# Kernel optimization log

Measured on AMD Instinct MI355X. Metric: run time of the kernel, lower is better.

The kernel has to match this reference:

```python
"""One layer of a hybrid autoregressive decoder trunk (parallel gated branches).

Inputs:
  x : (BATCH, SEQ, D_MODEL) residual stream
  p : (DEPTH, BATCH, SEQ, PLE_DIM) per-layer input embeddings
  plus per-layer weights stacked along a leading DEPTH axis.
Output: (BATCH, SEQ, D_MODEL).

Per layer:
  h = RMSNorm(x)
  [q k v | B C u | gate_attn gate_conv] = h @ W_in        (one combined projection)
  y_attn = W_attn_out( StickBreakingAttn(q, k, v) )       (8 heads x 64, strictly causal)
  y_conv = W_conv_out( B * causal_dwconv3( C * u ) )      (512 channels, 8 groups)
  m = sigmoid(gate_attn) * y_attn + sigmoid(gate_conv) * y_conv
  x = x + RMSNorm(m @ W_o)
  x = x + RMSNorm( relu(RMSNorm(x) @ W_up)^2 @ W_down )
  x = x + sigmoid(RMSNorm(x) @ W_pg) * (p[i] @ W_pp)
"""
import jax, jax.numpy as jnp
from jax import lax
import numpy as np

D_MODEL = 1024
BATCH = 4
SEQ = 8192
DEPTH = 1

N_ATTN_HEADS = 8
HEAD_DIM = 64
ATTN_WIDTH = N_ATTN_HEADS * HEAD_DIM
CONV_WIDTH = 512
CONV_K = 3
D_FF = 4 * D_MODEL
PLE_DIM = 256
Q_BLOCK = 128
EPS = 1e-6
SPLIT_SIZES = (ATTN_WIDTH, ATTN_WIDTH, ATTN_WIDTH, CONV_WIDTH, CONV_WIDTH, CONV_WIDTH, D_MODEL, D_MODEL)
SPLIT_POINTS = tuple(int(v) for v in np.cumsum(SPLIT_SIZES)[:-1])
D_IN = sum(SPLIT_SIZES)


def rms_norm(x, g):
    xf = x.astype(jnp.float32)
    var = jnp.mean(xf * xf, axis=-1, keepdims=True)
    return (xf * lax.rsqrt(var + EPS) * g.astype(jnp.float32)).astype(x.dtype)


def stick_breaking_attention(q, k, v):
    b, h, s, dh = q.shape
    nblk = s // Q_BLOCK
    scale = dh ** -0.5
    kf = k.astype(jnp.float32)
    vf = v.astype(jnp.float32)
    q_blocks = q.reshape(b, h, nblk, Q_BLOCK, dh).transpose(2, 0, 1, 3, 4)
    key_pos = jnp.arange(s, dtype=jnp.int32)
    starts = jnp.arange(nblk, dtype=jnp.int32) * Q_BLOCK

    def block(args):
        qb, start = args
        z = jnp.einsum('bhqd,bhkd->bhqk', qb.astype(jnp.float32), kf) * scale
        q_pos = start + jnp.arange(Q_BLOCK, dtype=jnp.int32)
        causal = key_pos[None, :] < q_pos[:, None]
        log_beta = jax.nn.log_sigmoid(z)
        log_keep = jnp.where(causal, log_beta - z, 0.0)
        between = lax.cumsum(log_keep, axis=3, reverse=True) - log_keep
        w = jnp.where(causal, jnp.exp(log_beta + between), 0.0)
        return jnp.einsum('bhqk,bhkd->bhqd', w, vf)

    out = lax.map(block, (q_blocks, starts))
    return out.transpose(1, 2, 0, 3, 4).reshape(b, h, s, dh).astype(q.dtype)


def causal_depthwise_conv(u, w):
    c = u.shape[-1]
    return lax.conv_general_dilated(
        u, w[:, None, :].astype(u.dtype), window_strides=(1,),
        padding=((CONV_K - 1, 0),), dimension_numbers=('NWC', 'WIO', 'NWC'),
        feature_group_count=c)


def setup_inputs(seed: int = 0) -> dict:
    key = jax.random.key(seed)
    ks = jax.random.split(key, 20)
    f32 = jnp.float32

    def nrm(k, shape, fan_in):
        return jax.random.normal(k, shape, f32) * (fan_in ** -0.5)

    def gain(k, shape):
        return jnp.ones(shape, f32) + 0.05 * jax.random.normal(k, shape, f32)

    return {
        'x': jax.random.normal(ks[0], (BATCH, SEQ, D_MODEL), f32),
        'p': jax.random.normal(ks[1], (DEPTH, BATCH, SEQ, PLE_DIM), f32),
        'g_pre_mix': gain(ks[2], (DEPTH, D_MODEL)),
        'w_in': nrm(ks[3], (DEPTH, D_MODEL, D_IN), D_MODEL),
        'b_gate': 0.1 * jax.random.normal(ks[4], (DEPTH, 2 * D_MODEL), f32),
        'w_conv': nrm(ks[5], (DEPTH, CONV_K, CONV_WIDTH), CONV_K),
        'w_attn_out': nrm(ks[6], (DEPTH, ATTN_WIDTH, D_MODEL), ATTN_WIDTH),
        'w_conv_out': nrm(ks[7], (DEPTH, CONV_WIDTH, D_MODEL), CONV_WIDTH),
        'w_o': nrm(ks[8], (DEPTH, D_MODEL, D_MODEL), D_MODEL),
        'g_post_mix': gain(ks[9], (DEPTH, D_MODEL)),
        'g_pre_mlp': gain(ks[10], (DEPTH, D_MODEL)),
        'w_up': nrm(ks[11], (DEPTH, D_MODEL, D_FF), D_MODEL),
        'w_down': nrm(ks[12], (DEPTH, D_FF, D_MODEL), D_FF),
        'g_post_mlp': gain(ks[13], (DEPTH, D_MODEL)),
        'g_ple': gain(ks[14], (DEPTH, D_MODEL)),
        'w_ple_gate': nrm(ks[15], (DEPTH, D_MODEL, D_MODEL), D_MODEL),
        'w_ple_proj': nrm(ks[16], (DEPTH, PLE_DIM, D_MODEL), PLE_DIM),
    }


def reference(x, p, g_pre_mix, w_in, b_gate, w_conv, w_attn_out, w_conv_out, w_o,
              g_post_mix, g_pre_mlp, w_up, w_down, g_post_mlp, g_ple, w_ple_gate, w_ple_proj):
    bsz, seq, _ = x.shape
    for i in range(DEPTH):
        h = rms_norm(x, g_pre_mix[i])
        proj = h @ w_in[i]
        q, k, v, cb, cc, cu, ga, gc = jnp.split(proj, SPLIT_POINTS, axis=-1)

        def heads(t):
            return t.reshape(bsz, seq, N_ATTN_HEADS, HEAD_DIM).transpose(0, 2, 1, 3)

        o = stick_breaking_attention(heads(q), heads(k), heads(v))
        o = o.transpose(0, 2, 1, 3).reshape(bsz, seq, ATTN_WIDTH)
        y_attn = o @ w_attn_out[i]

        y_conv = (cb * causal_depthwise_conv(cc * cu, w_conv[i])) @ w_conv_out[i]

        gates = jax.nn.sigmoid(jnp.concatenate([ga, gc], axis=-1) + b_gate[i])
        gate_attn, gate_conv = jnp.split(gates, 2, axis=-1)
        mixed = (gate_attn * y_attn + gate_conv * y_conv) @ w_o[i]
        x = x + rms_norm(mixed, g_post_mix[i])

        h = rms_norm(x, g_pre_mlp[i])
        f = jnp.square(jax.nn.relu(h @ w_up[i])) @ w_down[i]
        x = x + rms_norm(f, g_post_mlp[i])

        ple_gate = jax.nn.sigmoid(rms_norm(x, g_ple[i]) @ w_ple_gate[i])
        x = x + ple_gate * (p[i] @ w_ple_proj[i])
    return x
```

## Files before the change

kernel.hip:

```cpp
#include <hip/hip_runtime.h>
#include <hip/hip_cooperative_groups.h>
#include <cstdio>
#include <cstdint>
namespace cg = cooperative_groups;
namespace pg8 {
#define PG8_LAS __attribute__((address_space(3)))
typedef unsigned short bf16_t;
typedef short bf16x8 __attribute__((ext_vector_type(8)));
typedef float f32x4 __attribute__((ext_vector_type(4)));
typedef unsigned u32x4 __attribute__((ext_vector_type(4)));
constexpr int BM = 256, BK = 64, HALF = 128, HTB = HALF * BK * 2  , STAGE_BYTES = 8 * HTB, NXCD = 8, WGM = 8;

__host__ __device__ __forceinline__ int lds_byte(int r, int c) { const int st = (r >> 4) * 2 + (c >> 5), rr = r & 15, cc = c & 31, ob = rr * 64 + cc * 2; return st * 1024 + (ob ^ (((ob >> 9) & 1) << 5)); }
__host__ __device__ __forceinline__ void stage_rc(int b, int& R, int& C) { const int st = b / 1024, sb = b % 1024, swz = sb ^ (((sb >> 9) & 1) << 5); R = (st >> 1) * 16 + swz / 64; C = (st & 1) * 32 + (swz % 64) / 2; }
__host__ __device__ __forceinline__ int perm32(int rho) { const int n = rho >> 4, i = rho & 15; return 8 * (i >> 2) + 4 * n + (i & 3); }

struct Unit { int pm, pn; };
struct Gemm { const bf16_t* A; const bf16_t* Bt; int M, N, K; };

struct StaticOrder {
    int nM, nN, nwg, G, c;
    __host__ __device__ void init(int M, int N, int G_, int c_) { nM = M / BM; nN = N / BM; nwg = nM * nN; G = G_; c = c_; }
    __host__ __device__ bool next(int i, Unit& u) const {
        const long L = (long)i * G + c; if (L >= nwg) return false;
// ... 3 lines not shown
    }
    __device__ __forceinline__ void a_ready(const Unit&) const {}
    __device__ __forceinline__ void done(const Unit&) const {}
};

__device__ __forceinline__ unsigned cvt_pk_bf16(float lo, float hi) { unsigned r; asm volatile("v_cvt_pk_bf16_f32 %0, %1, %2" : "=v"(r) : "v"(lo), "v"(hi)); return r; }
typedef float f32x2 __attribute__((ext_vector_type(2)));
typedef __bf16 bf16x2_t __attribute__((ext_vector_type(2)));
__device__ __forceinline__ unsigned pk_bf16(float lo, float hi) { f32x2 v = {lo, hi}; bf16x2_t b = __builtin_convertvector(v, bf16x2_t); return __builtin_bit_cast(unsigned, b); }
__device__ __forceinline__ float bf_lo(unsigned w) { return __uint_as_float(w << 16); }
__device__ __forceinline__ float bf_hi(unsigned w) { return __uint_as_float(w & 0xffff0000u); }
__device__ __forceinline__ float sigmoidf_fast(float x) { return __builtin_amdgcn_rcpf(1.0f + __builtin_amdgcn_exp2f(-1.4426950408889634f * x)); }
__device__ __forceinline__ u32x4 pack8(const f32x4 a, const f32x4 b) { u32x4 w; w.x = pk_bf16(a[0], a[1]); w.y = pk_bf16(a[2], a[3]); w.z = pk_bf16(b[0], b[1]); w.w = pk_bf16(b[2], b[3]); return w; }
__device__ __forceinline__ void unpack8(const u32x4 w, f32x4& a, f32x4& b) { a = (f32x4){bf_lo(w.x), bf_hi(w.x), bf_lo(w.y), bf_hi(w.y)}; b = (f32x4){bf_lo(w.z), bf_hi(w.z), bf_lo(w.w), bf_hi(w.w)}; }

template <class F> struct EpiTile8 {
    static constexpr bool PERM = true, AFTER_DRAIN = false;
    F f;
    __device__ __forceinline__ void operator()(const f32x4 (&acc)[2][2][4][2], const Unit& u, int wr, int wc, int fr, int fq) const {
        const int row0 = u.pm * BM + wr * 64 + fr, col0 = u.pn * BM + wc * 32 + 8 * fq;
#pragma unroll
        for (int ai = 0; ai < 2; ++ai)
#pragma unroll
            for (int m = 0; m < 4; ++m)
#pragma unroll
                for (int bj = 0; bj < 2; ++bj) f(row0 + ai * HALF + m * 16, col0 + bj * HALF, u.pn, acc[ai][bj][m][0], acc[ai][bj][m][1]);
    }
};
struct FProj { bf16_t* O; const float* bgate;
    __device__ __forceinline__ void operator()(int row, int col, int pn, f32x4 v0, f32x4 v1) const {
        if (pn >= 12) { const f32x4 b0 = *(const f32x4*)(bgate + col - 3072), b1 = *(const f32x4*)(bgate + col - 3072 + 4);
#pragma unroll
            for (int i = 0; i < 4; ++i) { v0[i] = sigmoidf_fast(v0[i] + b0[i]); v1[i] = sigmoidf_fast(v1[i] + b1[i]); } }
        *(u32x4*)(O + (size_t)row * 5120 + col) = pack8(v0, v1); } };
struct FMixA { bf16_t* MB; const bf16_t* G;
    __device__ __forceinline__ void operator()(int row, int col, int, f32x4 v0, f32x4 v1) const {
        f32x4 g0, g1; unpack8(*(const u32x4*)(G + (size_t)row * 5120 + col), g0, g1);
        *(u32x4*)(MB + (size_t)row * 1024 + col) = pack8(v0 * g0, v1 * g1); } };
struct FMixC { bf16_t* MB; const bf16_t* G;
    __device__ __forceinline__ void operator()(int row, int col, int, f32x4 v0, f32x4 v1) const {
        f32x4 g0, g1, m0, m1; unpack8(*(const u32x4*)(G + (size_t)row * 5120 + col), g0, g1); unpack8(*(const u32x4*)(MB + (size_t)row * 1024 + col), m0, m1);
        *(u32x4*)(MB + (size_t)row * 1024 + col) = pack8(m0 + v0 * g0, m1 + v1 * g1); } };
template <int ACT  > struct FStore { bf16_t* O; int ldc;
    __device__ __forceinline__ void operator()(int row, int col, int, f32x4 v0, f32x4 v1) const {
        if (ACT == 1) {
#pragma unroll
            for (int i = 0; i < 4; ++i) { const float a = fmaxf(v0[i], 0.f), b = fmaxf(v1[i], 0.f); v0[i] = a * a; v1[i] = b * b; } }
        if (ACT == 2) {
#pragma unroll
            for (int i = 0; i < 4; ++i) { v0[i] = sigmoidf_fast(v0[i]); v1[i] = sigmoidf_fast(v1[i]); } }
        *(u32x4*)(O + (size_t)row * ldc + col) = pack8(v0, v1); } };
struct FFinal { float* out; const bf16_t* GB;
    __device__ __forceinline__ void operator()(int row, int col, int, f32x4 v0, f32x4 v1) const {
        f32x4 g0, g1; unpack8(*(const u32x4*)(GB + (size_t)row * 1024 + col), g0, g1);
        float* p = out + (size_t)row * 1024 + col; const f32x4 x0 = *(const f32x4*)p, x1 = *(const f32x4*)(p + 4);
        *(f32x4*)p = x0 + g0 * v0; *(f32x4*)(p + 4) = x1 + g1 * v1; } };

struct PanelRms {
    unsigned* xbuf;
    unsigned* cnt;
    float eps;
    __device__ __forceinline__ void run(const f32x4 (&v)[2][2][4][2], const Unit& u, int wr, int wc, int fr, int fq, PG8_LAS unsigned char* tb, int wid, int lane) const {
        PG8_LAS float* P = (PG8_LAS float*)tb;
        PG8_LAS float* S = (PG8_LAS float*)(tb + 4096);
#pragma unroll
        for (int ai = 0; ai < 2; ++ai)
#pragma unroll
            for (int m = 0; m < 4; ++m) {
                float s = 0.f;
#pragma unroll
                for (int bj = 0; bj < 2; ++bj)
#pragma unroll
                    for (int n = 0; n < 2; ++n) { const f32x4 x = v[ai][bj][m][n]; s += (x[0] * x[0] + x[1] * x[1]) + (x[2] * x[2] + x[3] * x[3]); }
                s += __shfl_xor(s, 16); s += __shfl_xor(s, 32);
                if (fq == 0) P[(ai * HALF + wr * 64 + m * 16 + fr) * 4 + wc] = s;
            }
        asm volatile("s_waitcnt lgkmcnt(0)" ::: "memory"); __builtin_amdgcn_s_barrier(); asm volatile("" ::: "memory");
        const int row = wid * 32 + (lane & 31);
        if (lane < 32) {
            const f32x4 a = *(const PG8_LAS f32x4*)(P + row * 4);
            __hip_atomic_store(xbuf + ((size_t)(u.pm * BM + row) * 4 + u.pn), __float_as_uint((a[0] + a[1]) + (a[2] + a[3])), __ATOMIC_RELAXED, __HIP_MEMORY_SCOPE_AGENT);
        }
        asm volatile("s_waitcnt vmcnt(0)" ::: "memory");
        if (lane == 0) __hip_atomic_fetch_add(cnt + 64 * u.pm, 1u, __ATOMIC_RELAXED, __HIP_MEMORY_SCOPE_AGENT);
        if (wid == 0) {
            unsigned sp = 0;
            while ((unsigned)__builtin_amdgcn_readfirstlane(__hip_atomic_load(cnt + 64 * u.pm, __ATOMIC_RELAXED, __HIP_MEMORY_SCOPE_AGENT)) < 32u) { __builtin_amdgcn_s_sleep(2); if (++sp > (1u << 22)) break; }
            __builtin_amdgcn_fence(__ATOMIC_ACQUIRE, "agent");
        }
        asm volatile("s_waitcnt vmcnt(0) lgkmcnt(0)" ::: "memory"); __builtin_amdgcn_s_barrier(); asm volatile("" ::: "memory");
        if (lane < 32) {
            const unsigned* slot = xbuf + (size_t)(u.pm * BM + row) * 4; float t = 0.f;
#pragma unroll
            for (int k = 0; k < 4; ++k) t += __uint_as_float(__hip_atomic_load(slot + k, __ATOMIC_RELAXED, __HIP_MEMORY_SCOPE_AGENT));
            S[row] = 1.0f / sqrtf(t * (1.0f / 1024.0f) + eps);
        }
        asm volatile("s_waitcnt lgkmcnt(0)" ::: "memory"); __builtin_amdgcn_s_barrier(); asm volatile("" ::: "memory");
    }
};
struct EpiRmsResRms {
    static constexpr bool PERM = true, AFTER_DRAIN = false;
    const float* base; float* out; bf16_t* xn; const float* g1; const float* g2; PanelRms st1, st2; PG8_LAS unsigned char* tb;
    __device__ __forceinline__ void operator()(f32x4 (&acc)[2][2][4][2], const Unit& u, int wr, int wc, int fr, int fq) const {
        const int wid = wr * 4 + wc, lane = fq * 16 + fr;
        const PG8_LAS float* S = (const PG8_LAS float*)(tb + 4096);
        const int col0 = u.pn * BM + wc * 32 + 8 * fq;
        st1.run(acc, u, wr, wc, fr, fq, tb, wid, lane);
        {
            f32x4 gv[2][2];
#pragma unroll
            for (int bj = 0; bj < 2; ++bj) { gv[bj][0] = *(const f32x4*)(g1 + col0 + bj * HALF); gv[bj][1] = *(const f32x4*)(g1 + col0 + bj * HALF + 4); }
#pragma unroll
            for (int ai = 0; ai < 2; ++ai)
#pragma unroll
                for (int m = 0; m < 4; ++m) { const int r = ai * HALF + wr * 64 + m * 16 + fr; const float rs = S[r]; const float* bp = base + (size_t)(u.pm * BM + r) * 1024 + col0;
#pragma unroll
                    for (int bj = 0; bj < 2; ++bj)
#pragma unroll
                        for (int n = 0; n < 2; ++n) { const f32x4 bs = *(const f32x4*)(bp + bj * HALF + 4 * n); acc[ai][bj][m][n] = bs + acc[ai][bj][m][n] * rs * gv[bj][n]; }
                    asm volatile("" : "+v"(acc[ai][0][m][0]), "+v"(acc[ai][0][m][1]), "+v"(acc[ai][1][m][0]), "+v"(acc[ai][1][m][1]));
                    if (m & 1) asm volatile("" ::: "memory"); }
        }
        st2.run(acc, u, wr, wc, fr, fq, tb, wid, lane);
        {
            f32x4 gv[2][2];
#pragma unroll
            for (int bj = 0; bj < 2; ++bj) { gv[bj][0] = *(const f32x4*)(g2 + col0 + bj * HALF); gv[bj][1] = *(const f32x4*)(g2 + col0 + bj * HALF + 4); }
#pragma unroll
            for (int ai = 0; ai < 2; ++ai)
#pragma unroll
                for (int m = 0; m < 4; ++m) { const int r = ai * HALF + wr * 64 + m * 16 + fr; const float rs = S[r]; const size_t off = (size_t)(u.pm * BM + r) * 1024 + col0;
#pragma unroll
                    for (int bj = 0; bj < 2; ++bj) { const f32x4 a = acc[ai][bj][m][0], b = acc[ai][bj][m][1];
                        *(f32x4*)(out + off + bj * HALF) = a; *(f32x4*)(out + off + bj * HALF + 4) = b;
                        *(u32x4*)(xn + off + bj * HALF) = pack8(a * rs * gv[bj][0], b * rs * gv[bj][1]); }
                    asm volatile("" ::: "memory"); }
        }
    }
};

template <class Epi, class Sched, bool ALIGN_EPI = false, bool SP2 = false>
__device__ __forceinline__ void gemm_phase(PG8_LAS unsigned char* lds, const Gemm g, const Sched& S, const Epi& E) {
    const int tid = threadIdx.x, wid = __builtin_amdgcn_readfirstlane(tid >> 6), lane = tid & 63, wr = wid >> 2, wc = wid & 3, fr = lane & 15, fq = lane >> 4;
    const int K = g.K, nt = K / BK;
    unsigned voffA[2], voffB[2];
#pragma unroll
    for (int i = 0; i < 2; ++i) { int R, C; stage_rc(tid * 16 + i * 8192, R, C); const int Rb = Epi::PERM ? ((R & ~31) + perm32(R & 31)) : R;
        voffA[i] = (unsigned)(R * K + C) * 2u; voffB[i] = (unsigned)(Rb * K + C) * 2u; }
    const size_t kstep = (size_t)(BK * 2);
    const size_t hstep = (size_t)HALF * K * 2;
    const size_t tstep = 2 * hstep;
    const unsigned ldsw = (unsigned)wid * 1024u;
    const int aoff = lds_byte(wr * 64 + fr, fq * 8), boff = lds_byte(wc * 32 + fr, fq * 8);
#define PG8_SA(b, h) (((b) * 2 + (h)) * HTB)
#define PG8_SB(b, h) ((4 + (b) * 2 + (h)) * HTB)
#define PG8_STAGE(bufoff, gbase, voff) do { _Pragma("unroll") for (int _i = 0; _i < 2; ++_i) \
        __builtin_amdgcn_global_load_lds((const unsigned*)((const char*)(gbase) + (voff)[_i]), (PG8_LAS unsigned*)(lds + (bufoff) + ldsw + _i * 8192), 16, 0, 0); } while (0)
#define PG8_LDA(dst, b, h) do { _Pragma("unroll") for (int m = 0; m < 4; ++m) _Pragma("unroll") for (int k = 0; k < 2; ++k) dst[m][k] = *(const PG8_LAS bf16x8*)(lds + PG8_SA(b, h) + aoff + m * 2048 + k * 1024); } while (0)
#define PG8_LDB(dst, b, h) do { _Pragma("unroll") for (int n = 0; n < 2; ++n) _Pragma("unroll") for (int k = 0; k < 2; ++k) dst[n][k] = *(const PG8_LAS bf16x8*)(lds + PG8_SB(b, h) + boff + n * 2048 + k * 1024); } while (0)
#define PG8_MMA(ai, bj, At, Bt) do { __builtin_amdgcn_s_setprio(1); _Pragma("unroll") for (int m = 0; m < 4; ++m) _Pragma("unroll") for (int n = 0; n < 2; ++n) _Pragma("unroll") for (int k = 0; k < 2; ++k) \
        acc[ai][bj][m][n] = __builtin_amdgcn_mfma_f32_16x16x32_bf16(Bt[n][k], At[m][k], acc[ai][bj][m][n], 0, 0, 0); __builtin_amdgcn_s_setprio(0); } while (0)
#define PG8_WAIT_V(n) asm volatile("s_waitcnt vmcnt(" #n ")" ::: "memory")
#define PG8_WAIT_L(n) asm volatile("s_waitcnt lgkmcnt(" #n ")" ::: "memory")
#define PG8_BAR __builtin_amdgcn_s_barrier()
#define PG8_SCHED __builtin_amdgcn_sched_barrier(0)
    Unit cur, nxt; int ui = 0;
// ... 82 lines not shown
#undef PG8_SB
#undef PG8_STAGE
#undef PG8_LDA
#undef PG8_LDB
#undef PG8_MMA
#undef PG8_WAIT_V
#undef PG8_WAIT_L
#undef PG8_BAR
#undef PG8_SCHED
}
}

constexpr int NWAVES = 8;
constexpr int BATCH = 4, SEQ = 8192, D = 1024, M = BATCH * SEQ, DIN = 5120, FF = 4096, PLE = 256, AW = 512, NH = 8, HD = 64;
constexpr float EPS = 1e-6f;
constexpr int C_Q = 0, C_K = 512, C_V = 1024, C_CB = 1536, C_CC = 2048, C_CU = 2560, C_GA = 3072, C_GC = 4096;
constexpr size_t MiB = 1u << 20;
constexpr size_t WS_WIN = 1 * MiB, WS_WA = 11 * MiB, WS_WC = 12 * MiB, WS_WO = 13 * MiB, WS_WUP = 15 * MiB, WS_WDN = 23 * MiB, WS_WPG = 31 * MiB, WS_WPP = 33 * MiB;
constexpr size_t WS_R1 = 34 * MiB;
constexpr size_t WS_R2 = 98 * MiB;
constexpr size_t WS_R3 = 162 * MiB;
constexpr size_t WS_PB = 482 * MiB;
constexpr size_t WS_XB = 500 * MiB;
constexpr size_t WS_END = 504 * MiB;
constexpr size_t WS_CNT = 65536;
constexpr int RING_BYTES = 131072, LDS_BYTES = 147456;

#define GAS __attribute__((address_space(1)))
#define LAS __attribute__((address_space(3)))
typedef unsigned short bf16;
typedef unsigned v4u __attribute__((ext_vector_type(4)));
typedef unsigned v2u __attribute__((ext_vector_type(2)));
typedef float f32x4 __attribute__((ext_vector_type(4)));
typedef float f32x16 __attribute__((ext_vector_type(16)));
typedef short bf16x8 __attribute__((ext_vector_type(8)));
using pg8::pk_bf16; using pg8::bf_lo; using pg8::bf_hi;
#define LDS_WAIT() asm volatile("s_waitcnt lgkmcnt(0)" ::: "memory")

#define XB_TMO      128
#define XB_XCNT(j)  (256  + 64 * (j))
#define XB_XSUB(j)  (1280 + 64 * (j))
#define XB_XGEN(j)  (2304 + 64 * (j))
#define XB_TOP      3328
#define XB_TOPGEN   3392
#define XCD_BAR_WORDS 3456
#define XB_SPIN_CAP (1u << 18)

// ... 42 lines not shown
            asm volatile("s_waitcnt vmcnt(0)" ::: "memory");
            const unsigned og = xb_add(&bar[XB_TOP], 1u);
            const unsigned tg = og / nx;
            if (og + 1u == (tg + 1u) * nx) xb_add(&bar[XB_TOPGEN], 1u);
            else XB_SPIN(xb_ld(&bar[XB_TOPGEN]) == tg, bar);
            __builtin_amdgcn_fence(__ATOMIC_ACQUIRE, "agent");
            xb_add(&bar[XB_XGEN(b.x)], 1u);
            asm volatile("s_waitcnt vmcnt(0)" ::: "memory");
        } else {
            XB_SPIN(xb_ld(&bar[XB_XGEN(b.x)]) == gen, bar);
            __builtin_amdgcn_fence(__ATOMIC_ACQUIRE, "agent");
            asm volatile("s_waitcnt vmcnt(0)" ::: "memory");
        }
    }
    __syncthreads();
}


__device__ __forceinline__ float wave_sum(float v) {
#pragma unroll
    for (int o = 1; o < 64; o <<= 1) v += __shfl_xor(v, o);
    return v;
}
__device__ __forceinline__ void p0_transpose_item(const float* W, int K, int N, bf16* WT, LAS float* scr, int item, int lane) {
    const int nblk = N / 32, kb = item / nblk, nb = item % nblk, k0 = 64 * kb, n0 = 32 * nb;
#pragma unroll 8
    for (int i = 0; i < 32; ++i) { const int kk = 2 * i + (lane >> 5); scr[kk * 33 + (lane & 31)] = W[(size_t)(k0 + kk) * N + n0 + (lane & 31)]; }
    LDS_WAIT(); asm volatile("" ::: "memory");
    const int c = lane & 7;
#pragma unroll
    for (int j = 0; j < 4; ++j) { const int n = (lane >> 3) + 8 * j; const LAS float* s = scr + (8 * c) * 33 + n;
        v4u o; o.x = pk_bf16(s[0 * 33], s[1 * 33]); o.y = pk_bf16(s[2 * 33], s[3 * 33]); o.z = pk_bf16(s[4 * 33], s[5 * 33]); o.w = pk_bf16(s[6 * 33], s[7 * 33]);
        *(v4u*)(WT + (size_t)(n0 + n) * K + k0 + 8 * c) = o; }
    LDS_WAIT(); asm volatile("" ::: "memory");
}
__device__ __forceinline__ void rms_row_to_bf16(const float* xrow, const float* g, bf16* orow, int lane) {
    const f32x4* xr = (const f32x4*)xrow + lane; const f32x4* gr = (const f32x4*)g + lane;
    f32x4 v[4]; float s = 0.f;
#pragma unroll
    for (int j = 0; j < 4; ++j) { v[j] = xr[64 * j]; s += (v[j].x * v[j].x + v[j].y * v[j].y) + (v[j].z * v[j].z + v[j].w * v[j].w); }
    const float rstd = 1.0f / sqrtf(wave_sum(s) * (1.f / D) + EPS);
    v2u* o8 = (v2u*)orow + lane;
#pragma unroll
    for (int j = 0; j < 4; ++j) { const f32x4 gg = gr[64 * j]; v2u w; w.x = pk_bf16(v[j].x * rstd * gg.x, v[j].y * rstd * gg.y); w.y = pk_bf16(v[j].z * rstd * gg.z, v[j].w * rstd * gg.w); o8[64 * j] = w; }
}
__device__ __forceinline__ void res_norm_row(const bf16* yrow, const float* base, float* out, const float* g1, const float* g2, bf16* xn, int lane) {
    const v2u* yr = (const v2u*)yrow + lane; const f32x4* br = (const f32x4*)base + lane; const f32x4* g1r = (const f32x4*)g1 + lane; const f32x4* g2r = (const f32x4*)g2 + lane;
    f32x4 y[4], x[4]; float s = 0.f;
#pragma unroll
    for (int j = 0; j < 4; ++j) { const v2u w = yr[64 * j]; y[j] = (f32x4){bf_lo(w.x), bf_hi(w.x), bf_lo(w.y), bf_hi(w.y)}; x[j] = br[64 * j];
// ... 96 lines not shown
        pg8::unpack8(*(const v4u*)(PROJ + (size_t)(t_start - 1) * DIN + C_CC + c0), a0, a1); pg8::unpack8(*(const v4u*)(PROJ + (size_t)(t_start - 1) * DIN + C_CU + c0), b0, b1); m1a = a0 * b0; m1b = a1 * b1;
    }
#pragma unroll 4
    for (int t = 0; t < 16; ++t) {
        const bf16* rowp = PROJ + (size_t)(t_start + t) * DIN + c0;
        f32x4 a0, a1, b0, b1, g0, g1;
        pg8::unpack8(*(const v4u*)(rowp + C_CC), a0, a1); pg8::unpack8(*(const v4u*)(rowp + C_CU), b0, b1); pg8::unpack8(*(const v4u*)(rowp + C_CB), g0, g1);
        const f32x4 ma = a0 * b0, mb = a1 * b1;
        const f32x4 ra = g0 * (w0a * m2a + w1a * m1a + w2a * ma), rb = g1 * (w0b * m2b + w1b * m1b + w2b * mb);
        *(v4u*)(CM + (size_t)(t_start + t) * AW + c0) = pg8::pack8(ra, rb);
        m2a = m1a; m2b = m1b; m1a = ma; m1b = mb;
    }
}

struct Args { const float* in[17]; float* out; unsigned char* ws; int ph_lo, ph_hi; };
__global__ void __launch_bounds__(NWAVES * 64, 2) fwd_megakernel(Args args) {
    extern __shared__ __attribute__((aligned(16))) unsigned char lds_raw[];
    LAS unsigned char* lds = (LAS unsigned char*)lds_raw;
    cg::grid_group grid = cg::this_grid();
    const int tid = threadIdx.x, lane = tid & 63, wave = __builtin_amdgcn_readfirstlane(tid >> 6);
    const int G = gridDim.x, bx = blockIdx.x;
    const int gw = bx * NWAVES + wave, NGW = G * NWAVES;
    unsigned char* ws = args.ws;
    const float* x = args.in[0]; const float* p = args.in[1]; const float* g_pre_mix = args.in[2]; const float* w_in = args.in[3]; const float* b_gate = args.in[4];
    const float* w_conv = args.in[5]; const float* w_attn_out = args.in[6]; const float* w_conv_out = args.in[7]; const float* w_o = args.in[8]; const float* g_post_mix = args.in[9];
    const float* g_pre_mlp = args.in[10]; const float* w_up = args.in[11]; const float* w_down = args.in[12]; const float* g_post_mlp = args.in[13]; const float* g_ple = args.in[14];
    const float* w_ple_gate = args.in[15]; const float* w_ple_proj = args.in[16];
    float* out = args.out;
    bf16* Win_t = (bf16*)(ws + WS_WIN); bf16* Wa_t = (bf16*)(ws + WS_WA); bf16* Wc_t = (bf16*)(ws + WS_WC); bf16* Wo_t = (bf16*)(ws + WS_WO);
    bf16* Wup_t = (bf16*)(ws + WS_WUP); bf16* Wdn_t = (bf16*)(ws + WS_WDN); bf16* Wpg_t = (bf16*)(ws + WS_WPG); bf16* Wpp_t = (bf16*)(ws + WS_WPP);
    bf16* R1 = (bf16*)(ws + WS_R1); bf16* R2 = (bf16*)(ws + WS_R2); bf16* R3 = (bf16*)(ws + WS_R3); bf16* PB = (bf16*)(ws + WS_PB);
    bf16* XN = R1; bf16* MB = R1; bf16* Y6 = R1; bf16* GB = R1;
    bf16* OB = R2; bf16* CM = R2 + (size_t)M * AW; bf16* XN2 = R2; bf16* XN3 = R2;
    bf16* PROJ = R3; bf16* Y4 = R3; bf16* HB = R3;
    const int lo = args.ph_lo, hi = args.ph_hi;
    volatile LAS unsigned* bst = (volatile LAS unsigned*)(lds + RING_BYTES + 384);
    if (tid < 2) bst[tid] = 0u;
    __syncthreads();
    if (lo < 0) grid.sync();
    XcdBarrier bar; bar.bar = (unsigned*)ws; bar.x = 0; bar.st = bst;
    if (hi - lo > 1) bar = xcd_barrier_post((unsigned*)ws, bst);
#ifndef PROBE_DUP_MASK
#define PROBE_DUP_MASK 0
#endif
#ifndef PROBE_DUP_SYNC
#define PROBE_DUP_SYNC 0
#endif
#define IN(k) (lo <= (k) && (k) < hi)
#define REP(k) for (int rep_ = 0; rep_ < (((PROBE_DUP_MASK >> (k)) & 1) ? 2 : 1); ++rep_)
#define SEAM(k) do { if (IN(k) && IN((k) + 1)) { xcd_barrier(bar); if (PROBE_DUP_SYNC) xcd_barrier(bar); } } while (0)

    if (IN(0)) REP(0) {
        LAS float* scr = (LAS float*)(lds + wave * 16384);
        constexpr int I_IN = (D / 64) * (DIN / 32), I_A = (AW / 64) * (D / 32), I_O = (D / 64) * (D / 32), I_UP = (D / 64) * (FF / 32), I_DN = (FF / 64) * (D / 32), I_PP = (PLE / 64) * (D / 32);
        constexpr int NITEMS = I_IN + 2 * I_A + 2 * I_O + I_UP + I_DN + I_PP;
        for (int it = gw; it < NITEMS; it += NGW) {
            int r = it;
            if (r < I_IN) { p0_transpose_item(w_in, D, DIN, Win_t, scr, r, lane); continue; } r -= I_IN;
            if (r < I_A) { p0_transpose_item(w_attn_out, AW, D, Wa_t, scr, r, lane); continue; } r -= I_A;
            if (r < I_A) { p0_transpose_item(w_conv_out, AW, D, Wc_t, scr, r, lane); continue; } r -= I_A;
            if (r < I_O) { p0_transpose_item(w_o, D, D, Wo_t, scr, r, lane); continue; } r -= I_O;
            if (r < I_UP) { p0_transpose_item(w_up, D, FF, Wup_t, scr, r, lane); continue; } r -= I_UP;
            if (r < I_DN) { p0_transpose_item(w_down, FF, D, Wdn_t, scr, r, lane); continue; } r -= I_DN;
            if (r < I_O) { p0_transpose_item(w_ple_gate, D, D, Wpg_t, scr, r, lane); continue; } r -= I_O;
            p0_transpose_item(w_ple_proj, PLE, D, Wpp_t, scr, r, lane);
        }
        for (int m = gw; m < M; m += NGW) rms_row_to_bf16(x + (size_t)m * D, g_pre_mix, XN + (size_t)m * D, lane);
        for (int i = bx * (NWAVES * 64) + tid; i < M * PLE / 8; i += G * NWAVES * 64) {
            const f32x4 a = *(const f32x4*)(p + (size_t)i * 8), b2 = *(const f32x4*)(p + (size_t)i * 8 + 4);
            *(v4u*)(PB + (size_t)i * 8) = pg8::pack8(a, b2);
        }
        __syncthreads();
    }
    SEAM(0);
    if (IN(1)) REP(1) {
        pg8::Gemm g{XN, Win_t, M, DIN, D}; pg8::StaticOrder S; S.init(M, DIN, G, bx);
        pg8::EpiTile8<pg8::FProj> E{{PROJ, b_gate}};
        pg8::gemm_phase<pg8::EpiTile8<pg8::FProj>, pg8::StaticOrder, true, true>(lds, g, S, E);
    }
    SEAM(1);
    if (IN(2)) REP(2) {
        constexpr int NQT = SEQ / 32, NUNITS = BATCH * NH * NQT;
        for (int u = gw; u < NUNITS; u += NGW) { const int qt = u % NQT, bh = u / NQT; attn_unit(PROJ, OB, bh / NH, bh % NH, qt, lane); }
        for (int it = bx * (NWAVES * 64) + tid; it < (M / 16) * 64; it += G * NWAVES * 64) conv_item(PROJ, w_conv, CM, it);
        __syncthreads();
    }
    SEAM(2);
    if (IN(3)) REP(3) {
        { pg8::Gemm g{OB, Wa_t, M, D, AW}; pg8::StaticOrder S; S.init(M, D, G, bx);
          pg8::EpiTile8<pg8::FMixA> E{{MB, PROJ + C_GA}};
          pg8::gemm_phase<pg8::EpiTile8<pg8::FMixA>, pg8::StaticOrder, true, true>(lds, g, S, E); }
        { pg8::Gemm g{CM, Wc_t, M, D, AW}; pg8::StaticOrder S; S.init(M, D, G, bx);
          pg8::EpiTile8<pg8::FMixC> E{{MB, PROJ + C_GC}};
          pg8::gemm_phase<pg8::EpiTile8<pg8::FMixC>, pg8::StaticOrder, true, true>(lds, g, S, E); }
    }
    SEAM(3);
    if (IN(4)) REP(4) {
        pg8::Gemm g{MB, Wo_t, M, D, D}; pg8::StaticOrder S; S.init(M, D, G, bx);
        pg8::PanelRms s1{(unsigned*)(ws + WS_XB), (unsigned*)(ws + WS_CNT), EPS}, s2{(unsigned*)(ws + WS_XB + 512 * 1024), (unsigned*)(ws + WS_CNT + 32768), EPS};
        pg8::EpiRmsResRms E{x, out, XN2, g_post_mix, g_pre_mlp, s1, s2, lds + RING_BYTES + 1024};
        pg8::gemm_phase<pg8::EpiRmsResRms, pg8::StaticOrder, true, true>(lds, g, S, E);
    }
    SEAM(4);
    if (IN(6)) REP(6) {
        pg8::Gemm g{XN2, Wup_t, M, FF, D}; pg8::StaticOrder S; S.init(M, FF, G, bx);
        pg8::EpiTile8<pg8::FStore<1>> E{{HB, FF}};
        pg8::gemm_phase<pg8::EpiTile8<pg8::FStore<1>>, pg8::StaticOrder, true, true>(lds, g, S, E);
    }
    SEAM(6);
    if (IN(7)) REP(7) {
        pg8::Gemm g{HB, Wdn_t, M, D, FF}; pg8::StaticOrder S; S.init(M, D, G, bx);
        pg8::PanelRms s1{(unsigned*)(ws + WS_XB + 2 * 512 * 1024), (unsigned*)(ws + WS_CNT + 2 * 32768), EPS}, s2{(unsigned*)(ws + WS_XB + 3 * 512 * 1024), (unsigned*)(ws + WS_CNT + 3 * 32768), EPS};
        pg8::EpiRmsResRms E{out, out, XN3, g_post_mlp, g_ple, s1, s2, lds + RING_BYTES + 1024};
        pg8::gemm_phase<pg8::EpiRmsResRms, pg8::StaticOrder, true, true>(lds, g, S, E);
    }
    SEAM(7);
    if (IN(9)) REP(9) {
        { pg8::Gemm g{XN3, Wpg_t, M, D, D}; pg8::StaticOrder S; S.init(M, D, G, bx);
          pg8::EpiTile8<pg8::FStore<2>> E{{GB, D}};
          pg8::gemm_phase<pg8::EpiTile8<pg8::FStore<2>>, pg8::StaticOrder, true, true>(lds, g, S, E); }
        { pg8::Gemm g{PB, Wpp_t, M, D, PLE}; pg8::StaticOrder S; S.init(M, D, G, bx);
          pg8::EpiTile8<pg8::FFinal> E{{out, GB}};
          pg8::gemm_phase<pg8::EpiTile8<pg8::FFinal>, pg8::StaticOrder, true, true>(lds, g, S, E); }
    }
#undef IN
#undef SEAM
}

#ifndef MK_N_LAUNCHES
#define MK_N_LAUNCHES 1
#endif
constexpr int N_PHASES = 10;
extern "C" void kernel_launch(void* const* d_in, const int* in_sizes, int n_in, void* d_out, int out_size, void* d_ws, size_t ws_size, hipStream_t stream) {
    static int grid = 0;
    if (grid == 0) {
        if (n_in != 17 || in_sizes[0] != M * D || out_size != M * D || ws_size < WS_END) { fprintf(stderr, "kernel_launch: unexpected shapes (n_in %d, in0 %d, out %d, ws %zu)\n", n_in, n_in > 0 ? in_sizes[0] : -1, out_size, ws_size); grid = -1; return; }
        int dev = 0, cus = 0, per_cu = 0;
        hipGetDevice(&dev); hipDeviceGetAttribute(&cus, hipDeviceAttributeMultiprocessorCount, dev);
        if (hipFuncSetAttribute((const void*)fwd_megakernel, hipFuncAttributeMaxDynamicSharedMemorySize, LDS_BYTES) != hipSuccess) { fprintf(stderr, "kernel_launch: hipFuncSetAttribute failed\n"); grid = -1; return; }
        if (hipOccupancyMaxActiveBlocksPerMultiprocessor(&per_cu, (const void*)fwd_megakernel, NWAVES * 64, LDS_BYTES) != hipSuccess || per_cu < 1) { fprintf(stderr, "kernel_launch: occupancy query says %d\n", per_cu); per_cu = 1; }
        (void)hipGetLastError();
        grid = cus * per_cu;
        fprintf(stderr, "kernel_launch: grid %d (cus %d x %d)\n", grid, cus, per_cu);
    }
    if (grid < 0) return;
    Args a{};
    for (int i = 0; i < 17; ++i) a.in[i] = (const float*)d_in[i];
    a.out = (float*)d_out; a.ws = (unsigned char*)d_ws;
#if MK_N_LAUNCHES == 1
// ... 10 lines not shown
```

Measured before the change: 1.390 ms.

## Defer pre-MLP/PLE RMSNorm into consumer GEMMs and overlap weight prep with attention

The RMS-residual epilogues no longer do a second panel-wide norm pass. They store the un-normalised bf16 residual and per-tile partial sums of squares, and the next GEMM (up-proj, ple-gate) applies the row rstd in its epilogue, with the norm gains folded into the transposed weights. The residual stream is kept in bf16 between stages instead of fp32. Weight transposes, the conv and the p conversion move from phase 0 into the attention phase on alternating waves, and the PLE projection GEMM runs before the up-proj. This removes a cross-workgroup sync and extra passes, at the cost of some precision in the residual.

```diff
diff --git a/kernel.hip b/kernel.hip
--- a/kernel.hip
+++ b/kernel.hip
@@ -49,27 +49,36 @@
 #pragma unroll
         for (int ai = 0; ai < 2; ++ai)
 #pragma unroll
-            for (int m = 0; m < 4; ++m)
-#pragma unroll
-                for (int bj = 0; bj < 2; ++bj) f(row0 + ai * HALF + m * 16, col0 + bj * HALF, u.pn, acc[ai][bj][m][0], acc[ai][bj][m][1]);
+            for (int m = 0; m < 4; ++m) {
+                const int row = row0 + ai * HALF + m * 16;
+                float rs = 1.f; if constexpr (F::ROWSCALE) rs = f.rowscale(row);
+#pragma unroll
+                for (int bj = 0; bj < 2; ++bj) f(row, col0 + bj * HALF, u.pn, acc[ai][bj][m][0], acc[ai][bj][m][1], rs);
+                if (F::FENCE && (m & 1)) asm volatile("" ::: "memory");
+            }
     }
 };
-struct FProj { bf16_t* O; const float* bgate;
-    __device__ __forceinline__ void operator()(int row, int col, int pn, f32x4 v0, f32x4 v1) const {
+__device__ __forceinline__ float rstd16(const float* ssp, int row, float eps) {
+    const f32x4* q = (const f32x4*)(ssp + (size_t)row * 16); const f32x4 a = q[0], b = q[1], c = q[2], d = q[3];
+    const float t = (((a[0] + a[1]) + (a[2] + a[3])) + ((b[0] + b[1]) + (b[2] + b[3]))) + (((c[0] + c[1]) + (c[2] + c[3])) + ((d[0] + d[1]) + (d[2] + d[3])));
+    return 1.0f / sqrtf(t * (1.0f / 1024.0f) + eps);
+}
+struct FProj { static constexpr bool FENCE = false, ROWSCALE = false; bf16_t* O; const float* bgate;
+    __device__ __forceinline__ void operator()(int row, int col, int pn, f32x4 v0, f32x4 v1, float) const {
         if (pn >= 12) { const f32x4 b0 = *(const f32x4*)(bgate + col - 3072), b1 = *(const f32x4*)(bgate + col - 3072 + 4);
 #pragma unroll
             for (int i = 0; i < 4; ++i) { v0[i] = sigmoidf_fast(v0[i] + b0[i]); v1[i] = sigmoidf_fast(v1[i] + b1[i]); } }
         *(u32x4*)(O + (size_t)row * 5120 + col) = pack8(v0, v1); } };
-struct FMixA { bf16_t* MB; const bf16_t* G;
-    __device__ __forceinline__ void operator()(int row, int col, int, f32x4 v0, f32x4 v1) const {
+struct FMixA { static constexpr bool FENCE = false, ROWSCALE = false; bf16_t* MB; const bf16_t* G;
+    __device__ __forceinline__ void operator()(int row, int col, int, f32x4 v0, f32x4 v1, float) const {
         f32x4 g0, g1; unpack8(*(const u32x4*)(G + (size_t)row * 5120 + col), g0, g1);
         *(u32x4*)(MB + (size_t)row * 1024 + col) = pack8(v0 * g0, v1 * g1); } };
-struct FMixC { bf16_t* MB; const bf16_t* G;
-    __device__ __forceinline__ void operator()(int row, int col, int, f32x4 v0, f32x4 v1) const {
+struct FMixC { static constexpr bool FENCE = true, ROWSCALE = false; bf16_t* MB; const bf16_t* G;
+    __device__ __forceinline__ void operator()(int row, int col, int, f32x4 v0, f32x4 v1, float) const {
         f32x4 g0, g1, m0, m1; unpack8(*(const u32x4*)(G + (size_t)row * 5120 + col), g0, g1); unpack8(*(const u32x4*)(MB + (size_t)row * 1024 + col), m0, m1);
         *(u32x4*)(MB + (size_t)row * 1024 + col) = pack8(m0 + v0 * g0, m1 + v1 * g1); } };
-template <int ACT  > struct FStore { bf16_t* O; int ldc;
-    __device__ __forceinline__ void operator()(int row, int col, int, f32x4 v0, f32x4 v1) const {
+template <int ACT  > struct FStore { static constexpr bool FENCE = false, ROWSCALE = false; bf16_t* O; int ldc;
+    __device__ __forceinline__ void operator()(int row, int col, int, f32x4 v0, f32x4 v1, float) const {
         if (ACT == 1) {
 #pragma unroll
             for (int i = 0; i < 4; ++i) { const float a = fmaxf(v0[i], 0.f), b = fmaxf(v1[i], 0.f); v0[i] = a * a; v1[i] = b * b; } }
@@ -77,10 +86,20 @@
 #pragma unroll
             for (int i = 0; i < 4; ++i) { v0[i] = sigmoidf_fast(v0[i]); v1[i] = sigmoidf_fast(v1[i]); } }
         *(u32x4*)(O + (size_t)row * ldc + col) = pack8(v0, v1); } };
-struct FFinal { float* out; const bf16_t* GB;
-    __device__ __forceinline__ void operator()(int row, int col, int, f32x4 v0, f32x4 v1) const {
-        f32x4 g0, g1; unpack8(*(const u32x4*)(GB + (size_t)row * 1024 + col), g0, g1);
-        float* p = out + (size_t)row * 1024 + col; const f32x4 x0 = *(const f32x4*)p, x1 = *(const f32x4*)(p + 4);
+struct FStoreRt { static constexpr bool FENCE = false, ROWSCALE = true; bf16_t* O; int ldc; int act; const float* ssp; float eps;
+    __device__ __forceinline__ float rowscale(int row) const { return act == 1 ? rstd16(ssp, row, eps) : 1.f; }
+    __device__ __forceinline__ void operator()(int row, int col, int, f32x4 v0, f32x4 v1, float rs) const {
+        if (act == 1) {
+#pragma unroll
+            for (int i = 0; i < 4; ++i) { const float a = fmaxf(v0[i] * rs, 0.f), b = fmaxf(v1[i] * rs, 0.f); v0[i] = a * a; v1[i] = b * b; } }
+        *(u32x4*)(O + (size_t)row * ldc + col) = pack8(v0, v1); } };
+struct FFinal { static constexpr bool FENCE = true, ROWSCALE = true; const bf16_t* X2; float* out; const bf16_t* PP; const float* ssp; float eps;
+    __device__ __forceinline__ float rowscale(int row) const { return rstd16(ssp, row, eps); }
+    __device__ __forceinline__ void operator()(int row, int col, int, f32x4 v0, f32x4 v1, float rs) const {
+        f32x4 g0, g1, x0, x1; unpack8(*(const u32x4*)(PP + (size_t)row * 1024 + col), g0, g1); unpack8(*(const u32x4*)(X2 + (size_t)row * 1024 + col), x0, x1);
+        float* p = out + (size_t)row * 1024 + col;
+#pragma unroll
+        for (int i = 0; i < 4; ++i) { v0[i] = sigmoidf_fast(v0[i] * rs); v1[i] = sigmoidf_fast(v1[i] * rs); }
         *(f32x4*)p = x0 + g0 * v0; *(f32x4*)(p + 4) = x1 + g1 * v1; } };
 
 struct PanelRms {
@@ -125,50 +144,38 @@
         asm volatile("s_waitcnt lgkmcnt(0)" ::: "memory"); __builtin_amdgcn_s_barrier(); asm volatile("" ::: "memory");
     }
 };
-struct EpiRmsResRms {
+template <bool BASE_BF16> struct EpiRmsRes {
     static constexpr bool PERM = true, AFTER_DRAIN = false;
-    const float* base; float* out; bf16_t* xn; const float* g1; const float* g2; PanelRms st1, st2; PG8_LAS unsigned char* tb;
+    const void* base; bf16_t* xb; const float* g1; float* ssp; PanelRms st; PG8_LAS unsigned char* tb;
     __device__ __forceinline__ void operator()(f32x4 (&acc)[2][2][4][2], const Unit& u, int wr, int wc, int fr, int fq) const {
         const int wid = wr * 4 + wc, lane = fq * 16 + fr;
         const PG8_LAS float* S = (const PG8_LAS float*)(tb + 4096);
         const int col0 = u.pn * BM + wc * 32 + 8 * fq;
-        st1.run(acc, u, wr, wc, fr, fq, tb, wid, lane);
-        {
-            f32x4 gv[2][2];
-#pragma unroll
-            for (int bj = 0; bj < 2; ++bj) { gv[bj][0] = *(const f32x4*)(g1 + col0 + bj * HALF); gv[bj][1] = *(const f32x4*)(g1 + col0 + bj * HALF + 4); }
-#pragma unroll
-            for (int ai = 0; ai < 2; ++ai)
-#pragma unroll
-                for (int m = 0; m < 4; ++m) { const int r = ai * HALF + wr * 64 + m * 16 + fr; const float rs = S[r]; const float* bp = base + (size_t)(u.pm * BM + r) * 1024 + col0;
-#pragma unroll
-                    for (int bj = 0; bj < 2; ++bj)
-#pragma unroll
-                        for (int n = 0; n < 2; ++n) { const f32x4 bs = *(const f32x4*)(bp + bj * HALF + 4 * n); acc[ai][bj][m][n] = bs + acc[ai][bj][m][n] * rs * gv[bj][n]; }
-                    asm volatile("" : "+v"(acc[ai][0][m][0]), "+v"(acc[ai][0][m][1]), "+v"(acc[ai][1][m][0]), "+v"(acc[ai][1][m][1]));
-                    if (m & 1) asm volatile("" ::: "memory"); }
-        }
-        st2.run(acc, u, wr, wc, fr, fq, tb, wid, lane);
-        {
-            f32x4 gv[2][2];
-#pragma unroll
-            for (int bj = 0; bj < 2; ++bj) { gv[bj][0] = *(const f32x4*)(g2 + col0 + bj * HALF); gv[bj][1] = *(const f32x4*)(g2 + col0 + bj * HALF + 4); }
-#pragma unroll
-            for (int ai = 0; ai < 2; ++ai)
-#pragma unroll
-                for (int m = 0; m < 4; ++m) { const int r = ai * HALF + wr * 64 + m * 16 + fr; const float rs = S[r]; const size_t off = (size_t)(u.pm * BM + r) * 1024 + col0;
-#pragma unroll
-                    for (int bj = 0; bj < 2; ++bj) { const f32x4 a = acc[ai][bj][m][0], b = acc[ai][bj][m][1];
-                        *(f32x4*)(out + off + bj * HALF) = a; *(f32x4*)(out + off + bj * HALF + 4) = b;
-                        *(u32x4*)(xn + off + bj * HALF) = pack8(a * rs * gv[bj][0], b * rs * gv[bj][1]); }
-                    asm volatile("" ::: "memory"); }
-        }
+        st.run(acc, u, wr, wc, fr, fq, tb, wid, lane);
+        f32x4 gv[2][2];
+#pragma unroll
+        for (int bj = 0; bj < 2; ++bj) { gv[bj][0] = *(const f32x4*)(g1 + col0 + bj * HALF); gv[bj][1] = *(const f32x4*)(g1 + col0 + bj * HALF + 4); }
+#pragma unroll
+        for (int ai = 0; ai < 2; ++ai)
+#pragma unroll
+            for (int m = 0; m < 4; ++m) { const int r = ai * HALF + wr * 64 + m * 16 + fr; const float rs = S[r]; const size_t off = (size_t)(u.pm * BM + r) * 1024 + col0; float s = 0.f;
+#pragma unroll
+                for (int bj = 0; bj < 2; ++bj) { f32x4 b0, b1;
+                    if (BASE_BF16) unpack8(*(const u32x4*)((const bf16_t*)base + off + bj * HALF), b0, b1);
+                    else { b0 = *(const f32x4*)((const float*)base + off + bj * HALF); b1 = *(const f32x4*)((const float*)base + off + bj * HALF + 4); }
+                    const f32x4 a = b0 + acc[ai][bj][m][0] * rs * gv[bj][0], b = b1 + acc[ai][bj][m][1] * rs * gv[bj][1];
+                    s += ((a[0] * a[0] + a[1] * a[1]) + (a[2] * a[2] + a[3] * a[3])) + ((b[0] * b[0] + b[1] * b[1]) + (b[2] * b[2] + b[3] * b[3]));
+                    *(u32x4*)(xb + off + bj * HALF) = pack8(a, b); }
+                s += __shfl_xor(s, 16); s += __shfl_xor(s, 32);
+                if (fq == 0) ssp[(size_t)(u.pm * BM + r) * 16 + u.pn * 4 + wc] = s;
+                if (m & 1) asm volatile("" ::: "memory"); }
     }
 };
 
 template <class Epi, class Sched, bool ALIGN_EPI = false, bool SP2 = false>
 __device__ __forceinline__ void gemm_phase(PG8_LAS unsigned char* lds, const Gemm g, const Sched& S, const Epi& E) {
-    const int tid = threadIdx.x, wid = __builtin_amdgcn_readfirstlane(tid >> 6), lane = tid & 63, wr = wid >> 2, wc = wid & 3, fr = lane & 15, fq = lane >> 4;
+    int tid_ = threadIdx.x; asm volatile("" : "+v"(tid_));
+    const int tid = tid_, wid = __builtin_amdgcn_readfirstlane(tid >> 6), lane = tid & 63, wr = wid >> 2, wc = wid & 3, fr = lane & 15, fq = lane >> 4;
     const int K = g.K, nt = K / BK;
     unsigned voffA[2], voffB[2];
 #pragma unroll
@@ -297,7 +304,8 @@
 constexpr size_t WS_R3 = 162 * MiB;
 constexpr size_t WS_PB = 482 * MiB;
 constexpr size_t WS_XB = 500 * MiB;
-constexpr size_t WS_END = 504 * MiB;
+constexpr size_t WS_SS2 = 501 * MiB, WS_SS3 = 503 * MiB;
+constexpr size_t WS_END = 505 * MiB;
 constexpr size_t WS_CNT = 65536;
 constexpr int RING_BYTES = 131072, LDS_BYTES = 147456;
 
@@ -386,10 +394,10 @@
     for (int o = 1; o < 64; o <<= 1) v += __shfl_xor(v, o);
     return v;
 }
-__device__ __forceinline__ void p0_transpose_item(const float* W, int K, int N, bf16* WT, LAS float* scr, int item, int lane) {
+__device__ __forceinline__ void p0_transpose_item(const float* W, int K, int N, bf16* WT, LAS float* scr, int item, int lane, const float* gain = nullptr) {
     const int nblk = N / 32, kb = item / nblk, nb = item % nblk, k0 = 64 * kb, n0 = 32 * nb;
 #pragma unroll 8
-    for (int i = 0; i < 32; ++i) { const int kk = 2 * i + (lane >> 5); scr[kk * 33 + (lane & 31)] = W[(size_t)(k0 + kk) * N + n0 + (lane & 31)]; }
+    for (int i = 0; i < 32; ++i) { const int kk = 2 * i + (lane >> 5); float v = W[(size_t)(k0 + kk) * N + n0 + (lane & 31)]; if (gain) v *= gain[k0 + kk]; scr[kk * 33 + (lane & 31)] = v; }
     LDS_WAIT(); asm volatile("" ::: "memory");
     const int c = lane & 7;
 #pragma unroll
@@ -532,17 +540,31 @@
     const int G = gridDim.x, bx = blockIdx.x;
     const int gw = bx * NWAVES + wave, NGW = G * NWAVES;
     unsigned char* ws = args.ws;
-    const float* x = args.in[0]; const float* p = args.in[1]; const float* g_pre_mix = args.in[2]; const float* w_in = args.in[3]; const float* b_gate = args.in[4];
-    const float* w_conv = args.in[5]; const float* w_attn_out = args.in[6]; const float* w_conv_out = args.in[7]; const float* w_o = args.in[8]; const float* g_post_mix = args.in[9];
-    const float* g_pre_mlp = args.in[10]; const float* w_up = args.in[11]; const float* w_down = args.in[12]; const float* g_post_mlp = args.in[13]; const float* g_ple = args.in[14];
-    const float* w_ple_gate = args.in[15]; const float* w_ple_proj = args.in[16];
+#define xin ((const float*)args.in[0])
+#define pin ((const float*)args.in[1])
+#define g_pre_mix ((const float*)args.in[2])
+#define w_in ((const float*)args.in[3])
+#define b_gate ((const float*)args.in[4])
+#define w_conv ((const float*)args.in[5])
+#define w_attn_out ((const float*)args.in[6])
+#define w_conv_out ((const float*)args.in[7])
+#define w_o ((const float*)args.in[8])
+#define g_post_mix ((const float*)args.in[9])
+#define g_pre_mlp ((const float*)args.in[10])
+#define w_up ((const float*)args.in[11])
+#define w_down ((const float*)args.in[12])
+#define g_post_mlp ((const float*)args.in[13])
+#define g_ple ((const float*)args.in[14])
+#define w_ple_gate ((const float*)args.in[15])
+#define w_ple_proj ((const float*)args.in[16])
     float* out = args.out;
     bf16* Win_t = (bf16*)(ws + WS_WIN); bf16* Wa_t = (bf16*)(ws + WS_WA); bf16* Wc_t = (bf16*)(ws + WS_WC); bf16* Wo_t = (bf16*)(ws + WS_WO);
     bf16* Wup_t = (bf16*)(ws + WS_WUP); bf16* Wdn_t = (bf16*)(ws + WS_WDN); bf16* Wpg_t = (bf16*)(ws + WS_WPG); bf16* Wpp_t = (bf16*)(ws + WS_WPP);
     bf16* R1 = (bf16*)(ws + WS_R1); bf16* R2 = (bf16*)(ws + WS_R2); bf16* R3 = (bf16*)(ws + WS_R3); bf16* PB = (bf16*)(ws + WS_PB);
-    bf16* XN = R1; bf16* MB = R1; bf16* Y6 = R1; bf16* GB = R1;
-    bf16* OB = R2; bf16* CM = R2 + (size_t)M * AW; bf16* XN2 = R2; bf16* XN3 = R2;
-    bf16* PROJ = R3; bf16* Y4 = R3; bf16* HB = R3;
+    bf16* XN = R1; bf16* MB = R1; bf16* PPB = R1;
+    bf16* OB = R2; bf16* CM = R2 + (size_t)M * AW; bf16* XB = R2;
+    float* SS2 = (float*)(ws + WS_SS2); float* SS3 = (float*)(ws + WS_SS3);
+    bf16* PROJ = R3; bf16* HB = R3;
     const int lo = args.ph_lo, hi = args.ph_hi;
     volatile LAS unsigned* bst = (volatile LAS unsigned*)(lds + RING_BYTES + 384);
     if (tid < 2) bst[tid] = 0u;
@@ -560,26 +582,11 @@
 #define REP(k) for (int rep_ = 0; rep_ < (((PROBE_DUP_MASK >> (k)) & 1) ? 2 : 1); ++rep_)
 #define SEAM(k) do { if (IN(k) && IN((k) + 1)) { xcd_barrier(bar); if (PROBE_DUP_SYNC) xcd_barrier(bar); } } while (0)
 
+    constexpr int I_IN = (D / 64) * (DIN / 32), I_A = (AW / 64) * (D / 32), I_O = (D / 64) * (D / 32), I_UP = (D / 64) * (FF / 32), I_DN = (FF / 64) * (D / 32), I_PP = (PLE / 64) * (D / 32);
     if (IN(0)) REP(0) {
         LAS float* scr = (LAS float*)(lds + wave * 16384);
-        constexpr int I_IN = (D / 64) * (DIN / 32), I_A = (AW / 64) * (D / 32), I_O = (D / 64) * (D / 32), I_UP = (D / 64) * (FF / 32), I_DN = (FF / 64) * (D / 32), I_PP = (PLE / 64) * (D / 32);
-        constexpr int NITEMS = I_IN + 2 * I_A + 2 * I_O + I_UP + I_DN + I_PP;
-        for (int it = gw; it < NITEMS; it += NGW) {
-            int r = it;
-            if (r < I_IN) { p0_transpose_item(w_in, D, DIN, Win_t, scr, r, lane); continue; } r -= I_IN;
-            if (r < I_A) { p0_transpose_item(w_attn_out, AW, D, Wa_t, scr, r, lane); continue; } r -= I_A;
-            if (r < I_A) { p0_transpose_item(w_conv_out, AW, D, Wc_t, scr, r, lane); continue; } r -= I_A;
-            if (r < I_O) { p0_transpose_item(w_o, D, D, Wo_t, scr, r, lane); continue; } r -= I_O;
-            if (r < I_UP) { p0_transpose_item(w_up, D, FF, Wup_t, scr, r, lane); continue; } r -= I_UP;
-            if (r < I_DN) { p0_transpose_item(w_down, FF, D, Wdn_t, scr, r, lane); continue; } r -= I_DN;
-            if (r < I_O) { p0_transpose_item(w_ple_gate, D, D, Wpg_t, scr, r, lane); continue; } r -= I_O;
-            p0_transpose_item(w_ple_proj, PLE, D, Wpp_t, scr, r, lane);
-        }
-        for (int m = gw; m < M; m += NGW) rms_row_to_bf16(x + (size_t)m * D, g_pre_mix, XN + (size_t)m * D, lane);
-        for (int i = bx * (NWAVES * 64) + tid; i < M * PLE / 8; i += G * NWAVES * 64) {
-            const f32x4 a = *(const f32x4*)(p + (size_t)i * 8), b2 = *(const f32x4*)(p + (size_t)i * 8 + 4);
-            *(v4u*)(PB + (size_t)i * 8) = pg8::pack8(a, b2);
-        }
+        for (int it = gw; it < I_IN; it += NGW) p0_transpose_item(w_in, D, DIN, Win_t, scr, it, lane);
+        for (int m = gw; m < M; m += NGW) rms_row_to_bf16(xin + (size_t)m * D, g_pre_mix, XN + (size_t)m * D, lane);
         __syncthreads();
     }
     SEAM(0);
@@ -591,8 +598,29 @@
     SEAM(1);
     if (IN(2)) REP(2) {
         constexpr int NQT = SEQ / 32, NUNITS = BATCH * NH * NQT;
-        for (int u = gw; u < NUNITS; u += NGW) { const int qt = u % NQT, bh = u / NQT; attn_unit(PROJ, OB, bh / NH, bh % NH, qt, lane); }
-        for (int it = bx * (NWAVES * 64) + tid; it < (M / 16) * 64; it += G * NWAVES * 64) conv_item(PROJ, w_conv, CM, it);
+        for (int pass = 0; pass < 2; ++pass) {
+            if ((pass ^ wave) & 1) {
+                LAS float* scr = (LAS float*)(lds + wave * 16384);
+                constexpr int NITEMS = 2 * I_A + 2 * I_O + I_UP + I_DN + I_PP;
+                for (int it = gw; it < NITEMS; it += NGW) {
+                    int r = it;
+                    if (r < I_A) { p0_transpose_item(w_attn_out, AW, D, Wa_t, scr, r, lane); continue; } r -= I_A;
+                    if (r < I_A) { p0_transpose_item(w_conv_out, AW, D, Wc_t, scr, r, lane); continue; } r -= I_A;
+                    if (r < I_O) { p0_transpose_item(w_o, D, D, Wo_t, scr, r, lane); continue; } r -= I_O;
+                    if (r < I_UP) { p0_transpose_item(w_up, D, FF, Wup_t, scr, r, lane, g_pre_mlp); continue; } r -= I_UP;
+                    if (r < I_DN) { p0_transpose_item(w_down, FF, D, Wdn_t, scr, r, lane); continue; } r -= I_DN;
+                    if (r < I_O) { p0_transpose_item(w_ple_gate, D, D, Wpg_t, scr, r, lane, g_ple); continue; } r -= I_O;
+                    p0_transpose_item(w_ple_proj, PLE, D, Wpp_t, scr, r, lane);
+                }
+                for (int it = gw * 64 + lane; it < (M / 16) * 64; it += NGW * 64) conv_item(PROJ, w_conv, CM, it);
+                for (int i = gw * 64 + lane; i < M * PLE / 8; i += NGW * 64) {
+                    const f32x4 a = *(const f32x4*)(pin + (size_t)i * 8), b2 = *(const f32x4*)(pin + (size_t)i * 8 + 4);
+                    *(v4u*)(PB + (size_t)i * 8) = pg8::pack8(a, b2);
+                }
+            } else {
+                for (int u = gw; u < NUNITS; u += NGW) { const int qt = u % NQT, bh = u / NQT; attn_unit(PROJ, OB, bh / NH, bh % NH, qt, lane); }
+            }
+        }
         __syncthreads();
     }
     SEAM(2);
@@ -607,34 +635,51 @@
     SEAM(3);
     if (IN(4)) REP(4) {
         pg8::Gemm g{MB, Wo_t, M, D, D}; pg8::StaticOrder S; S.init(M, D, G, bx);
-        pg8::PanelRms s1{(unsigned*)(ws + WS_XB), (unsigned*)(ws + WS_CNT), EPS}, s2{(unsigned*)(ws + WS_XB + 512 * 1024), (unsigned*)(ws + WS_CNT + 32768), EPS};
-        pg8::EpiRmsResRms E{x, out, XN2, g_post_mix, g_pre_mlp, s1, s2, lds + RING_BYTES + 1024};
-        pg8::gemm_phase<pg8::EpiRmsResRms, pg8::StaticOrder, true, true>(lds, g, S, E);
+        pg8::PanelRms s1{(unsigned*)(ws + WS_XB), (unsigned*)(ws + WS_CNT), EPS};
+        pg8::EpiRmsRes<false> E{xin, XB, g_post_mix, SS2, s1, lds + RING_BYTES + 1024};
+        pg8::gemm_phase<pg8::EpiRmsRes<false>, pg8::StaticOrder, true, true>(lds, g, S, E);
     }
     SEAM(4);
     if (IN(6)) REP(6) {
-        pg8::Gemm g{XN2, Wup_t, M, FF, D}; pg8::StaticOrder S; S.init(M, FF, G, bx);
-        pg8::EpiTile8<pg8::FStore<1>> E{{HB, FF}};
-        pg8::gemm_phase<pg8::EpiTile8<pg8::FStore<1>>, pg8::StaticOrder, true, true>(lds, g, S, E);
+        for (int pass = 0; pass < 2; ++pass) {
+            pg8::Gemm g = pass ? pg8::Gemm{XB, Wup_t, M, FF, D} : pg8::Gemm{PB, Wpp_t, M, D, PLE};
+            pg8::StaticOrder S; S.init(M, pass ? FF : D, G, bx);
+            pg8::EpiTile8<pg8::FStoreRt> E{{pass ? HB : PPB, pass ? FF : D, pass, SS2, EPS}};
+            pg8::gemm_phase<pg8::EpiTile8<pg8::FStoreRt>, pg8::StaticOrder, true, true>(lds, g, S, E);
+        }
     }
     SEAM(6);
     if (IN(7)) REP(7) {
         pg8::Gemm g{HB, Wdn_t, M, D, FF}; pg8::StaticOrder S; S.init(M, D, G, bx);
-        pg8::PanelRms s1{(unsigned*)(ws + WS_XB + 2 * 512 * 1024), (unsigned*)(ws + WS_CNT + 2 * 32768), EPS}, s2{(unsigned*)(ws + WS_XB + 3 * 512 * 1024), (unsigned*)(ws + WS_CNT + 3 * 32768), EPS};
-        pg8::EpiRmsResRms E{out, out, XN3, g_post_mlp, g_ple, s1, s2, lds + RING_BYTES + 1024};
-        pg8::gemm_phase<pg8::EpiRmsResRms, pg8::StaticOrder, true, true>(lds, g, S, E);
+        pg8::PanelRms s1{(unsigned*)(ws + WS_XB + 512 * 1024), (unsigned*)(ws + WS_CNT + 32768), EPS};
+        pg8::EpiRmsRes<true> E{XB, XB, g_post_mlp, SS3, s1, lds + RING_BYTES + 1024};
+        pg8::gemm_phase<pg8::EpiRmsRes<true>, pg8::StaticOrder, true, true>(lds, g, S, E);
     }
     SEAM(7);
     if (IN(9)) REP(9) {
-        { pg8::Gemm g{XN3, Wpg_t, M, D, D}; pg8::StaticOrder S; S.init(M, D, G, bx);
-          pg8::EpiTile8<pg8::FStore<2>> E{{GB, D}};
-          pg8::gemm_phase<pg8::EpiTile8<pg8::FStore<2>>, pg8::StaticOrder, true, true>(lds, g, S, E); }
-        { pg8::Gemm g{PB, Wpp_t, M, D, PLE}; pg8::StaticOrder S; S.init(M, D, G, bx);
-          pg8::EpiTile8<pg8::FFinal> E{{out, GB}};
-          pg8::gemm_phase<pg8::EpiTile8<pg8::FFinal>, pg8::StaticOrder, true, true>(lds, g, S, E); }
+        pg8::Gemm g{XB, Wpg_t, M, D, D}; pg8::StaticOrder S; S.init(M, D, G, bx);
+        pg8::EpiTile8<pg8::FFinal> E{{XB, out, PPB, SS3, EPS}};
+        pg8::gemm_phase<pg8::EpiTile8<pg8::FFinal>, pg8::StaticOrder, true, true>(lds, g, S, E);
     }
 #undef IN
 #undef SEAM
+#undef xin
+#undef pin
+#undef g_pre_mix
+#undef w_in
+#undef b_gate
+#undef w_conv
+#undef w_attn_out
+#undef w_conv_out
+#undef w_o
+#undef g_post_mix
+#undef g_pre_mlp
+#undef w_up
+#undef w_down
+#undef g_post_mlp
+#undef g_ple
+#undef w_ple_gate
+#undef w_ple_proj
 }
 
 #ifndef MK_N_LAUNCHES
```

Result: faster. 1.341 ms (-3.5%).
